# Optimization experiments

Hardware: AMD Instinct MI355X
Metric: run time of the kernel (lower is better)

The kernel has to match this reference:

```python
import math
import jax, jax.numpy as jnp
from jax import lax

D_MODEL = 1024
BATCH = 8
SEQ = 2048
DEPTH = 2

GRID_W = 64
CTX_LEN = 256
N_MIXERS = 2
N_HYENA = (DEPTH + 1) // 2
N_RGLRU = DEPTH // 2
D_FF = 2816
N_MOD = 9
MACARON = 0.5
NORM_EPS = 1e-6
POS_BASE = 10000.0
HY_WIDTH = D_MODEL
HY_SHORT = 3
HY_EMB = 33
HY_BANDS = (HY_EMB - 1) // 2
HY_FILTER_HIDDEN = 64
HY_FAST_DECAY = 0.3
HY_SLOW_DECAY = 1.5
HY_DECAY_TARGET = 1e-2
RG_WIDTH = D_MODEL
RG_HEADS = 4
RG_BLOCK = RG_WIDTH // RG_HEADS
RG_CONV = 4
RG_C = 8.0


F32 = jnp.float32


def rmsnorm(x, g):
    xf = x.astype(F32)
    y = xf * lax.rsqrt(jnp.mean(xf * xf, axis=-1, keepdims=True) + NORM_EPS)
    return (y * g.astype(F32)).astype(x.dtype)


def modulate(x, shift, scale):
    return x * (1 + scale) + shift


def dwconv(u, w, b):
    K = w.shape[0]
    L = u.shape[1]
    lo = (K - 1) // 2
    hi = K - 1 - lo
    up = jnp.pad(u, ((0, 0), (lo, hi), (0, 0)))
    out = b
    for k in range(K):
        out = out + up[:, k:k + L] * w[k]
    return out


def grid_pos_embed(L):
    rows = L // GRID_W
    row = jnp.repeat(jnp.arange(rows, dtype=F32), GRID_W)
    col = jnp.tile(jnp.arange(GRID_W, dtype=F32), rows)
    quarter = D_MODEL // 4
    omega = POS_BASE ** (-jnp.arange(quarter, dtype=F32) / quarter)
    def emb(p):
        ang = p[:, None] * omega[None]
        return jnp.concatenate([jnp.sin(ang), jnp.cos(ang)], axis=-1)
    return jnp.concatenate([emb(row), emb(col)], axis=-1)


def ffn_sublayer(x, shift, scale, gate, g_pre, g_post, w1, w3, w2):
    h = modulate(rmsnorm(x, g_pre), shift, scale)
    y = (jax.nn.silu(h @ w1) * (h @ w3)) @ w2
    return x + MACARON * gate * rmsnorm(y, g_post)


def hyena_filters(L, fw0, fb0, fw1, fb1, fw2, fb2, freq, fwout):
    t = jnp.linspace(0.0, 1.0, L, dtype=F32)[:, None]
    w = 2.0 * math.pi * jnp.arange(L, dtype=F32)[:, None] / L
    f = jnp.linspace(1e-4, HY_BANDS - 1, HY_BANDS, dtype=F32)[None]
    phase = f * w
    z = jnp.concatenate([t, jnp.cos(phase), -jnp.sin(phase)], axis=-1)
    hdn = jnp.sin(freq[0] * (z @ fw0 + fb0))
    hdn = jnp.sin(freq[1] * (hdn @ fw1 + fb1))
    hdn = jnp.sin(freq[2] * (hdn @ fw2 + fb2))
    filt = (hdn @ fwout).astype(F32)
    max_decay = math.log(HY_DECAY_TARGET) / HY_FAST_DECAY
    min_decay = math.log(HY_DECAY_TARGET) / HY_SLOW_DECAY
    deltas = jnp.abs(jnp.linspace(min_decay, max_decay, HY_WIDTH, dtype=F32))
    decay = jnp.exp(-t * deltas[None])
    return filt[:, :HY_WIDTH] * decay, filt[:, HY_WIDTH:] * decay


def bidir_long_conv(u, h_fwd, h_bwd, bias):
    L = u.shape[1]
    filt_circ = jnp.concatenate([h_fwd, jnp.zeros_like(h_fwd[:1]), h_bwd[:0:-1]], axis=0)
    k_f = jnp.fft.rfft(filt_circ, n=2 * L, axis=0)
    uf = u.astype(F32)
    u_f = jnp.fft.rfft(uf, n=2 * L, axis=1)
    y = jnp.fft.irfft(u_f * k_f[None], n=2 * L, axis=1)[:, :L]
    return (y + uf * bias.astype(F32)).astype(u.dtype)


def hyena_mixer(h, w_in, b_in, conv_w, conv_b, fw0, fb0, fw1, fb1, fw2, fb2, freq, fwout,
                filt_bias, w_out, b_out):
    L = h.shape[1]
    u = dwconv(h @ w_in + b_in, conv_w, conv_b)
    x0, x1, v = jnp.split(u, 3, axis=-1)
    h_fwd, h_bwd = hyena_filters(L, fw0, fb0, fw1, fb1, fw2, fb2, freq, fwout)
    y = x0 * bidir_long_conv(x1 * v, h_fwd, h_bwd, filt_bias)
    return y @ w_out + b_out


def rglru_coeffs(xc, wa, ba, wi, bi, lam):
    B, L, R = xc.shape
    xh = xc.reshape(B, L, RG_HEADS, RG_BLOCK)
    r = jax.nn.sigmoid((jnp.einsum('blhi,hij->blhj', xh, wa).reshape(B, L, R) + ba).astype(F32))
    i = jax.nn.sigmoid((jnp.einsum('blhi,hij->blhj', xh, wi).reshape(B, L, R) + bi).astype(F32))
    log_a = -RG_C * r * jax.nn.softplus(-lam.astype(F32))
    a = jnp.exp(log_a)
    b = jnp.sqrt(-jnp.expm1(2.0 * log_a)) * i * xc.astype(F32)
    return a, b


def linear_scan(a, b, h0, reverse):
    if h0 is not None:
        first = -1 if reverse else 0
        b = b.at[:, first].add(a[:, first] * h0)
    def combine(left, right):
        a_l, b_l = left
        a_r, b_r = right
        return a_r * a_l, a_r * b_l + b_r
    _, hs = lax.associative_scan(combine, (a, b), axis=1, reverse=reverse)
    return hs


def rglru_mixer(h_c, h_l, ctx_out, w_in, b_in, conv_w, conv_b, wa, ba, wi, bi, lam, w_out, b_out):
    def project(h):
        u = h @ w_in + b_in
        gate_br, rec_br = jnp.split(u, 2, axis=-1)
        return gate_br, dwconv(rec_br, conv_w, conv_b)
    g_c, xc_c = project(h_c)
    g_l, xc_l = project(h_l)
    y_l = 0.0
    y_c = 0.0
    for d, rev in enumerate((False, True)):
        a_c, b_c = rglru_coeffs(xc_c, wa[d], ba[d], wi[d], bi[d], lam[d])
        hs_c = linear_scan(a_c, b_c, None, rev)
        h_end = hs_c[:, 0] if rev else hs_c[:, -1]
        a_l, b_l = rglru_coeffs(xc_l, wa[d], ba[d], wi[d], bi[d], lam[d])
        y_l = y_l + linear_scan(a_l, b_l, h_end, rev)
        if ctx_out:
            y_c = y_c + hs_c
    out_l = ((y_l * jax.nn.gelu(g_l)) @ w_out + b_out).astype(h_l.dtype)
    out_c = ((y_c * jax.nn.gelu(g_c)) @ w_out + b_out).astype(h_c.dtype) if ctx_out else None
    return out_l, out_c


def setup_inputs(seed: int = 0) -> dict:
    key = jax.random.key(seed)
    ks = iter(jax.random.split(key, 64))
    def nrm(shape, scale):
        return jax.random.normal(next(ks), shape, F32) * scale
    D, F, R = D_MODEL, D_FF, RG_WIDTH
    H3 = 3 * HY_WIDTH
    FO = HY_FILTER_HIDDEN
    a_init = jax.random.uniform(next(ks), (N_RGLRU, 2, R), F32, 0.9, 0.999) ** (1.0 / RG_C)
    return {
        "x": nrm((BATCH, SEQ, D), 1.0),
        "c": nrm((BATCH, D), 1.0),
        "ctx": nrm((BATCH, CTX_LEN, D), 1.0),
        "c_ctx": nrm((D,), 1.0),
        "ada_w": nrm((DEPTH, D, N_MOD * D), D ** -0.5),
        "ada_b": nrm((DEPTH, N_MOD * D), 0.01),
        "norm_g": 1.0 + nrm((DEPTH, 6, D), 0.05),
        "ffn_w1": nrm((DEPTH, 2, D, F), D ** -0.5),
        "ffn_w3": nrm((DEPTH, 2, D, F), D ** -0.5),
        "ffn_w2": nrm((DEPTH, 2, F, D), F ** -0.5),
        "hy_w_in": nrm((N_HYENA, D, H3), D ** -0.5),
        "hy_b_in": nrm((N_HYENA, H3), 0.01),
        "hy_conv_w": nrm((N_HYENA, HY_SHORT, H3), HY_SHORT ** -0.5),
        "hy_conv_b": nrm((N_HYENA, H3), 0.01),
        "hy_fw0": nrm((N_HYENA, HY_EMB, FO), HY_EMB ** -0.5),
        "hy_fb0": nrm((N_HYENA, FO), 0.1),
        "hy_fw1": nrm((N_HYENA, FO, FO), FO ** -0.5),
        "hy_fb1": nrm((N_HYENA, FO), 0.1),
        "hy_fw2": nrm((N_HYENA, FO, FO), FO ** -0.5),
        "hy_fb2": nrm((N_HYENA, FO), 0.1),
        "hy_freq": 1.0 + nrm((N_HYENA, 3, FO), 0.05),
        "hy_fwout": nrm((N_HYENA, FO, 2 * HY_WIDTH), FO ** -0.5),
        "hy_filt_bias": nrm((N_HYENA, HY_WIDTH), 1.0),
        "hy_w_out": nrm((N_HYENA, HY_WIDTH, D), HY_WIDTH ** -0.5),
        "hy_b_out": nrm((N_HYENA, D), 0.01),
        "rg_w_in": nrm((N_RGLRU, D, 2 * R), D ** -0.5),
        "rg_b_in": nrm((N_RGLRU, 2 * R), 0.01),
        "rg_conv_w": nrm((N_RGLRU, RG_CONV, R), RG_CONV ** -0.5),
        "rg_conv_b": nrm((N_RGLRU, R), 0.01),
        "rg_wa": nrm((N_RGLRU, 2, RG_HEADS, RG_BLOCK, RG_BLOCK), RG_BLOCK ** -0.5),
        "rg_ba": nrm((N_RGLRU, 2, R), 0.01),
        "rg_wi": nrm((N_RGLRU, 2, RG_HEADS, RG_BLOCK, RG_BLOCK), RG_BLOCK ** -0.5),
        "rg_bi": nrm((N_RGLRU, 2, R), 0.01),
        "rg_lam": jnp.log(a_init) - jnp.log1p(-a_init),
        "rg_w_out": nrm((N_RGLRU, R, D), R ** -0.5),
        "rg_b_out": nrm((N_RGLRU, D), 0.01),
    }


def reference(x, c, ctx, c_ctx, ada_w, ada_b, norm_g, ffn_w1, ffn_w3, ffn_w2,
              hy_w_in, hy_b_in, hy_conv_w, hy_conv_b, hy_fw0, hy_fb0, hy_fw1, hy_fb1,
              hy_fw2, hy_fb2, hy_freq, hy_fwout, hy_filt_bias, hy_w_out, hy_b_out,
              rg_w_in, rg_b_in, rg_conv_w, rg_conv_b, rg_wa, rg_ba, rg_wi, rg_bi, rg_lam,
              rg_w_out, rg_b_out):
    L = x.shape[1]
    x = x + grid_pos_embed(L).astype(x.dtype)[None]
    s = ctx
    for i in range(DEPTH):
        kind = i % N_MIXERS
        j = i // N_MIXERS
        last = i == DEPTH - 1
        ctx_out = not last
        ctx_in = ctx_out or kind == 1
        g = norm_g[i]
        mod_l = jnp.split((jax.nn.silu(c) @ ada_w[i] + ada_b[i])[:, None, :], N_MOD, axis=-1)
        x = ffn_sublayer(x, mod_l[0], mod_l[1], mod_l[2], g[0], g[1],
                         ffn_w1[i, 0], ffn_w3[i, 0], ffn_w2[i, 0])
        if ctx_in:
            mod_c = jnp.split(jax.nn.silu(c_ctx) @ ada_w[i] + ada_b[i], N_MOD, axis=-1)
            s = ffn_sublayer(s, mod_c[0], mod_c[1], mod_c[2], g[0], g[1],
                             ffn_w1[i, 0], ffn_w3[i, 0], ffn_w2[i, 0])
            h_c = modulate(rmsnorm(s, g[2]), mod_c[3], mod_c[4])
        h_l = modulate(rmsnorm(x, g[2]), mod_l[3], mod_l[4])
        if kind == 0:
            hp = (hy_w_in[j], hy_b_in[j], hy_conv_w[j], hy_conv_b[j], hy_fw0[j], hy_fb0[j],
                  hy_fw1[j], hy_fb1[j], hy_fw2[j], hy_fb2[j], hy_freq[j], hy_fwout[j],
                  hy_filt_bias[j], hy_w_out[j], hy_b_out[j])
            y_l = hyena_mixer(h_l, *hp)
            y_c = hyena_mixer(h_c, *hp) if ctx_out else None
        else:
            y_l, y_c = rglru_mixer(h_c, h_l, ctx_out, rg_w_in[j], rg_b_in[j], rg_conv_w[j],
                                   rg_conv_b[j], rg_wa[j], rg_ba[j], rg_wi[j], rg_bi[j],
                                   rg_lam[j], rg_w_out[j], rg_b_out[j])
        x = x + mod_l[5] * rmsnorm(y_l, g[3])
        x = ffn_sublayer(x, mod_l[6], mod_l[7], mod_l[8], g[4], g[5],
                         ffn_w1[i, 1], ffn_w3[i, 1], ffn_w2[i, 1])
        if ctx_out:
            s = s + mod_c[5] * rmsnorm(y_c, g[3])
            s = ffn_sublayer(s, mod_c[6], mod_c[7], mod_c[8], g[4], g[5],
                             ffn_w1[i, 1], ffn_w3[i, 1], ffn_w2[i, 1])
    return x
```

## Files before the change

### kernel.hip

```cpp
#include <hip/hip_runtime.h>
#include <hip/hip_cooperative_groups.h>
#include <cstdio>
#include <cstdint>
namespace cg = cooperative_groups;

#define LAS __attribute__((address_space(3)))
typedef unsigned short bf16_t;
typedef short bf16x8 __attribute__((ext_vector_type(8)));
typedef float f32x4 __attribute__((ext_vector_type(4)));
typedef float f32x2 __attribute__((ext_vector_type(2)));
typedef unsigned u32x4 __attribute__((ext_vector_type(4)));
typedef unsigned u32x2 __attribute__((ext_vector_type(2)));

constexpr int T_ALL = 18432, T_LAT = 16384, DM = 1024, FF = 2816, SEQ = 2048, CTXL = 256, NB = 8;
constexpr int LDS_MAIN = 131072;
constexpr int LDS_BYTES = LDS_MAIN + 16;
constexpr int NPHASE = 26;
#define REPEAT_MASK 0u
constexpr size_t OFF_XS = 0;
constexpr size_t OFF_Y = OFF_XS + 8388608;
constexpr size_t OFF_H = OFF_Y + 37748736;
constexpr size_t OFF_BIG = OFF_H + 37748736;
constexpr size_t OFF_W = OFF_BIG + 113246208;
constexpr size_t OFF_MOD = OFF_W + 42991616;
constexpr size_t OFF_EXTRA = OFF_MOD + 663552;
constexpr size_t OFF_SP8 = OFF_EXTRA + 75497472;
constexpr size_t OFF_BAR = OFF_SP8 + 8192;
constexpr size_t WS_END = OFF_BAR + 16384;
constexpr size_t W_13_0 = 0, W_2_0 = 5767168, W_13_1 = 8650752, W_2_1 = 14417920, W_MIX = 17301504;
constexpr size_t W_HYIN = W_MIX, W_HYOUT = W_MIX + 3145728;
constexpr size_t W_RGIN = W_MIX, W_GATE = W_MIX + 2097152, W_RGOUT = W_MIX + 3145728;
constexpr size_t OFF_FILT = OFF_EXTRA;
constexpr size_t OFF_FILTC = OFF_EXTRA + 8388608;
constexpr size_t OFF_YP = OFF_EXTRA + 16777216;

#define PARG const __attribute__((address_space(4))) Params&
struct Params { const float* in[36]; float* out; unsigned char* ws; int ph_lo, ph_hi; };

__device__ __forceinline__ float bf2f(unsigned v) { return __uint_as_float(v << 16); }
__device__ __forceinline__ unsigned f2bf(float f) { unsigned u = __float_as_uint(f); u += 0x7FFFu + ((u >> 16) & 1u); return u >> 16; }
__device__ __forceinline__ unsigned pack2(float lo, float hi) { return f2bf(lo) | (f2bf(hi) << 16); }
__device__ __forceinline__ unsigned cvt_pk_bf16(float lo, float hi) { unsigned r; asm volatile("v_cvt_pk_bf16_f32 %0, %1, %2" : "=v"(r) : "v"(lo), "v"(hi)); return r; }
__device__ __forceinline__ float sigmoidf_(float x) { return __builtin_amdgcn_rcpf(1.0f + __expf(-x)); }
__device__ __forceinline__ float siluf_(float x) { return x * __builtin_amdgcn_rcpf(1.0f + __expf(-x)); }
__device__ __forceinline__ float geluf_(float x) { const float u = 0.7978845608f * (x + 0.044715f * x * x * x); const float e = __expf(2.0f * u); const float t = 1.0f - 2.0f * __builtin_amdgcn_rcpf(e + 1.0f); return 0.5f * x * (1.0f + t); }
__device__ __forceinline__ float wave_sum(float v) {
#pragma unroll
    for (int o = 32; o > 0; o >>= 1) v += __shfl_xor(v, o, 64);
    return v;
}

namespace pg8 {
constexpr int BM = 256, BK = 64, HALF = 128, HTB = HALF * BK * 2, NXCD = 8, WGM = 8;
__host__ __device__ __forceinline__ int lds_byte(int r, int c) { const int st = (r >> 4) * 2 + (c >> 5), rr = r & 15, cc = c & 31, ob = rr * 64 + cc * 2; return st * 1024 + (ob ^ (((ob >> 9) & 1) << 5)); }
__host__ __device__ __forceinline__ void stage_rc(int b, int& R, int& C) { const int st = b / 1024, sb = b % 1024, swz = sb ^ (((sb >> 9) & 1) << 5); R = (st >> 1) * 16 + swz / 64; C = (st & 1) * 32 + (swz % 64) / 2; }
__host__ __device__ __forceinline__ int perm32(int rho) { const int n = rho >> 4, i = rho & 15; return 8 * (i >> 2) + 4 * n + (i & 3); }
struct Unit { int pm, pn, ks, nt, koff; };
struct Gemm { const bf16_t* A; const bf16_t* Bt; int M, N, K, lda, ldb, agrp, agoff; };
struct StaticOrder {
    int nM, nN, nwg, G, c, nctx, KS, ntt;
    __device__ void init(int M_main, int N, int K, int G_, int c_, int ctx_panels, int ks_) { nM = M_main / BM; nN = N / BM; nwg = nM * nN; G = G_; c = c_; nctx = ctx_panels; KS = ks_; ntt = K / BK; }
    __device__ bool next(int i, Unit& u) const {
        const long L = (long)i * G + c;
        if (L >= nwg) {
            int e = (int)(L - nwg); if (e >= nctx * nN * KS) return false;
            u.ks = e % KS; e /= KS; u.pn = e % nN; u.pm = 64 + e / nN; u.nt = ntt / KS; u.koff = u.ks * u.nt * BK; return true;
        }
        int wgid = (int)L; { const int q = nwg / NXCD, r = nwg % NXCD, xcd = wgid % NXCD, off = wgid / NXCD; wgid = (xcd < r ? xcd * (q + 1) : r * (q + 1) + (xcd - r) * q) + off; }
        const int nig = WGM * nN, gid = wgid / nig, fm = gid * WGM, gsz = (nM - fm) < WGM ? (nM - fm) : WGM;
        u.pm = fm + ((wgid % nig) % gsz); u.pn = (wgid % nig) / gsz; u.ks = 0; u.nt = ntt; u.koff = 0; return true;
    }
};

template <class Epi>
__device__ __forceinline__ void gemm_phase(LAS unsigned char* lds, const Gemm g, const StaticOrder& S, const Epi& E) {
    const int tid = threadIdx.x, wid = __builtin_amdgcn_readfirstlane(tid >> 6), lane = tid & 63, wr = wid >> 2, wc = wid & 3, fr = lane & 15, fq = lane >> 4;
    unsigned voffA[2], voffB[2];
#pragma unroll
    for (int i = 0; i < 2; ++i) { int R, C; stage_rc(tid * 16 + i * 8192, R, C); const int Rb = Epi::PERM ? ((R & ~31) + perm32(R & 31)) : R;
        voffA[i] = (unsigned)(R * g.lda + C) * 2u; voffB[i] = (unsigned)(Rb * g.ldb + C) * 2u; }
    const size_t kstep = (size_t)(BK * 2);
    const size_t hstepA = (size_t)HALF * g.lda * 2, hstepB = (size_t)HALF * g.ldb * 2;
    const size_t tstepA = 2 * hstepA, tstepB = 2 * hstepB;
    const unsigned ldsw = (unsigned)wid * 1024u;
    const int aoff = lds_byte(wr * 64 + fr, fq * 8), boff = lds_byte(wc * 32 + fr, fq * 8);
#define PG8_SA(b, h) (((b) * 2 + (h)) * HTB)
#define PG8_SB(b, h) ((4 + (b) * 2 + (h)) * HTB)
#define PG8_STAGE(bufoff, gbase, voff) do { _Pragma("unroll") for (int _i = 0; _i < 2; ++_i) \
        __builtin_amdgcn_global_load_lds((const unsigned*)((const char*)(gbase) + (voff)[_i]), (LAS unsigned*)(lds + (bufoff) + ldsw + _i * 8192), 16, 0, 0); } while (0)
#define PG8_LDA(dst, b, h) do { _Pragma("unroll") for (int m = 0; m < 4; ++m) _Pragma("unroll") for (int k = 0; k < 2; ++k) dst[m][k] = *(const LAS bf16x8*)(lds + PG8_SA(b, h) + aoff + m * 2048 + k * 1024); } while (0)
#define PG8_LDB(dst, b, h) do { _Pragma("unroll") for (int n = 0; n < 2; ++n) _Pragma("unroll") for (int k = 0; k < 2; ++k) dst[n][k] = *(const LAS bf16x8*)(lds + PG8_SB(b, h) + boff + n * 2048 + k * 1024); } while (0)
#define PG8_MMA(ai, bj, At, Bt) do { __builtin_amdgcn_s_setprio(1); _Pragma("unroll") for (int m = 0; m < 4; ++m) _Pragma("unroll") for (int n = 0; n < 2; ++n) _Pragma("unroll") for (int k = 0; k < 2; ++k) \
        acc[ai][bj][m][n] = __builtin_amdgcn_mfma_f32_16x16x32_bf16(Bt[n][k], At[m][k], acc[ai][bj][m][n], 0, 0, 0); __builtin_amdgcn_s_setprio(0); } while (0)
#define PG8_WAIT_V(n) asm volatile("s_waitcnt vmcnt(" #n ")" ::: "memory")
#define PG8_WAIT_L(n) asm volatile("s_waitcnt lgkmcnt(" #n ")" ::: "memory")
#define PG8_BAR __builtin_amdgcn_s_barrier()
#define PG8_SCHED __builtin_amdgcn_sched_barrier(0)
#define PG8_UA(u) ((const char*)g.A + (size_t)(u).pm * tstepA + (size_t)((u).pn / g.agrp) * (size_t)g.agoff * 2 + (size_t)(u).koff * 2)
#define PG8_UB(u) ((const char*)g.Bt + (size_t)(u).pn * tstepB + (size_t)(u).koff * 2)
    Unit cur, nxt; int ui = 0;
    if (!S.next(0, cur)) return;
    f32x4 acc[2][2][4][2];
#pragma unroll
    for (int a = 0; a < 2; ++a)
#pragma unroll
        for (int b = 0; b < 2; ++b)
#pragma unroll
            for (int m = 0; m < 4; ++m)
#pragma unroll
                for (int n = 0; n < 2; ++n) acc[a][b][m][n] = (f32x4){0.f, 0.f, 0.f, 0.f};
    bf16x8 At[4][2], B0[2][2], B1[2][2];
    const char* cA = PG8_UA(cur); const char* cB = PG8_UB(cur);
    PG8_STAGE(PG8_SB(0, 0), cB, voffB); PG8_STAGE(PG8_SA(0, 0), cA, voffA); PG8_STAGE(PG8_SB(0, 1), cB + hstepB, voffB); PG8_STAGE(PG8_SA(0, 1), cA + hstepA, voffA);
    if (wr == 1) PG8_BAR;
    PG8_WAIT_V(4); PG8_BAR;
    PG8_STAGE(PG8_SB(1, 0), cB + kstep, voffB); PG8_STAGE(PG8_SA(1, 0), cA + kstep, voffA); PG8_STAGE(PG8_SB(1, 1), cB + hstepB + kstep, voffB);
    PG8_WAIT_V(6); PG8_BAR;
    for (;;) {
        const bool has_next = S.next(ui + 1, nxt);
        const char* nA = has_next ? PG8_UA(nxt) : cA; const char* nB = has_next ? PG8_UB(nxt) : cB;
        const int nt = cur.nt;
        for (int t = 0; t < nt; t += 2) {
            const bool last = (t == nt - 2);
            const char* a1 = cA + (size_t)(t + 1) * kstep;
            const char* a2 = last ? nA : cA + (size_t)(t + 2) * kstep; const char* b2 = last ? nB : cB + (size_t)(t + 2) * kstep;
            const char* a3 = a2 + kstep; const char* b3 = b2 + kstep;
            PG8_LDB(B0, 0, 0); PG8_SCHED; PG8_LDA(At, 0, 0); PG8_STAGE(PG8_SA(1, 1), a1 + hstepA, voffA);
            PG8_WAIT_L(8); PG8_BAR; PG8_WAIT_L(0); PG8_MMA(0, 0, At, B0); PG8_BAR; PG8_SCHED;
            PG8_LDB(B1, 0, 1); PG8_STAGE(PG8_SB(0, 0), b2, voffB);
            PG8_BAR; PG8_WAIT_L(0); PG8_MMA(0, 1, At, B1); PG8_BAR;
            PG8_LDA(At, 0, 1); PG8_STAGE(PG8_SA(0, 0), a2, voffA);
            PG8_BAR; PG8_WAIT_L(0); PG8_MMA(1, 0, At, B0); PG8_BAR; PG8_SCHED;
            PG8_STAGE(PG8_SB(0, 1), b2 + hstepB, voffB);
            PG8_WAIT_V(6); PG8_BAR; PG8_MMA(1, 1, At, B1); PG8_BAR;
            PG8_LDB(B0, 1, 0); PG8_SCHED; PG8_LDA(At, 1, 0); PG8_STAGE(PG8_SA(0, 1), a2 + hstepA, voffA);
            PG8_WAIT_L(8); PG8_BAR; PG8_WAIT_L(0); PG8_MMA(0, 0, At, B0); PG8_BAR; PG8_SCHED;
            PG8_LDB(B1, 1, 1); PG8_STAGE(PG8_SB(1, 0), b3, voffB);
            PG8_BAR; PG8_WAIT_L(0); PG8_MMA(0, 1, At, B1); PG8_BAR;
            PG8_LDA(At, 1, 1); PG8_STAGE(PG8_SA(1, 0), a3, voffA);
            PG8_BAR; PG8_WAIT_L(0); PG8_MMA(1, 0, At, B0); PG8_BAR; PG8_SCHED;
            PG8_STAGE(PG8_SB(1, 1), b3 + hstepB, voffB);
            PG8_WAIT_V(6); PG8_BAR; PG8_MMA(1, 1, At, B1); PG8_BAR;
        }
        E(acc, cur, wr, wc, fr, fq);
        if (!has_next) break;
#pragma unroll
        for (int a = 0; a < 2; ++a)
#pragma unroll
            for (int b = 0; b < 2; ++b)
#pragma unroll
                for (int m = 0; m < 4; ++m)
#pragma unroll
                    for (int n = 0; n < 2; ++n) acc[a][b][m][n] = (f32x4){0.f, 0.f, 0.f, 0.f};
        cur = nxt; cA = nA; cB = nB; ++ui;
    }
    PG8_WAIT_V(0);
    if (wr == 0) PG8_BAR;
    PG8_BAR;
#undef PG8_SA
#undef PG8_SB
#undef PG8_STAGE
#undef PG8_LDA
#undef PG8_LDB
#undef PG8_MMA
#undef PG8_WAIT_V
#undef PG8_WAIT_L
#undef PG8_BAR
#undef PG8_SCHED
#undef PG8_UA
#undef PG8_UB
}

struct EpiSwiglu {
    static constexpr bool PERM = true;
    bf16_t* O;
    __device__ __forceinline__ void operator()(const f32x4 (&acc)[2][2][4][2], const Unit& u, int wr, int wc, int fr, int fq) const {
        const int row0 = u.pm * BM + wr * 64 + fr, col0 = u.pn * 128 + wc * 32 + 8 * fq;
#pragma unroll
        for (int ai = 0; ai < 2; ++ai)
#pragma unroll
            for (int m = 0; m < 4; ++m) {
                bf16_t* rowp = O + (size_t)(row0 + ai * HALF + m * 16) * FF + col0;
                float v[8];
#pragma unroll
                for (int n = 0; n < 2; ++n)
#pragma unroll
                    for (int j = 0; j < 4; ++j) v[n * 4 + j] = siluf_(acc[ai][0][m][n][j]) * acc[ai][1][m][n][j];
                u32x4 w; w.x = cvt_pk_bf16(v[0], v[1]); w.y = cvt_pk_bf16(v[2], v[3]); w.z = cvt_pk_bf16(v[4], v[5]); w.w = cvt_pk_bf16(v[6], v[7]);
                *(u32x4*)rowp = w;
            }
    }
};
struct EpiBf16 {
    static constexpr bool PERM = true;
    bf16_t* O; int ldc; const float* cbias; const float* rbias; int split_cols; size_t split_stride; bf16_t* P;
// ... 261 lines not shown
#pragma unroll 16
        for (int e = 0; e < 64; ++e) { const float wv = W2[e * 64 + lane]; a0 += hB[(w * 2) * 64 + e] * wv; a1 += hB[(w * 2 + 1) * 64 + e] * wv; }
        __syncthreads();
        hA[(w * 2) * 64 + lane] = sinf(f0 * a0); hA[(w * 2 + 1) * 64 + lane] = sinf(f0 * a1);
    }
    __syncthreads();
    const float min_decay = -3.0701134573253945f, max_decay = -15.350567286626973f;
#pragma unroll 1
    for (int q = 0; q < 4; ++q) {
        const int n = tid + 512 * q;
        float acc[16];
#pragma unroll
        for (int i = 0; i < 16; ++i) acc[i] = 0.f;
#pragma unroll 1
        for (int e0 = 0; e0 < 64; e0 += 32) {
            float wv[32];
#pragma unroll
            for (int e = 0; e < 32; ++e) wv[e] = fwout[(e0 + e) * 2048 + n];
#pragma unroll
            for (int e = 0; e < 32; ++e)
#pragma unroll
                for (int i = 0; i < 16; ++i) acc[i] += hA[i * 64 + e0 + e] * wv[e];
        }
        const int c = n & 1023; const bool bwd = n >= 1024;
        const float delta = fabsf(min_decay + (float)c * ((max_decay - min_decay) / 1023.0f));
        bf16_t* dst = FT + (size_t)c * ldq;
#pragma unroll
        for (int i = 0; i < 16; ++i) {
            const int k = k0 + i;
            const float tk = (float)k / (float)(L - 1);
            const float val = acc[i] * __expf(-tk * delta);
            if (!bwd) dst[(L - 1) - k] = (bf16_t)f2bf(val);
            else if (k >= 1) dst[(L - 1) + k] = (bf16_t)f2bf(val);
        }
        if (k0 == 0 && !bwd) dst[2 * L - 1] = 0;
    }
    __syncthreads();
}
__device__ __forceinline__ void filter_phase(PARG p, LAS unsigned char* lds) {
    for (int item = (int)gridDim.x - 1 - (int)blockIdx.x; item < 144; item += gridDim.x) {
        if (item < 128) filter_item(p, lds, SEQ, item * 16, (bf16_t*)(p.ws + OFF_FILT), 4096);
        else filter_item(p, lds, CTXL, (item - 128) * 16, (bf16_t*)(p.ws + OFF_FILTC), 512);
    }
}

struct EwArgs { int init; int has_h; int nrows; float coef; int lres, gate_i, gpost_i; int lh, gpre_i, shift_i, scale_i; int nks; };
__device__ __forceinline__ void ew_phase(PARG p, const EwArgs a) {
    const int lane = threadIdx.x & 63, wv = threadIdx.x >> 6;
    const float* MOD = (const float*)(p.ws + OFF_MOD);
    const float* NG = p.in[6];
    const bf16_t* Y = (const bf16_t*)(p.ws + OFF_Y);
    bf16_t* H = (bf16_t*)(p.out);
    for (int row = blockIdx.x * 8 + wv; row < a.nrows; row += gridDim.x * 8) {
        const int midx = row < T_LAT ? (row >> 11) : 8;
        bf16_t* xp = (bf16_t*)(p.ws + OFF_H) + (size_t)row * DM;
        f32x4 x[4], g[4], sh[4], scl[4];
        if (a.has_h) {
#pragma unroll
            for (int q = 0; q < 4; ++q) {
                const int col = q * 256 + lane * 4;
                g[q] = *(const f32x4*)(NG + ((size_t)a.lh * 6 + a.gpre_i) * DM + col);
                sh[q] = *(const f32x4*)(MOD + ((size_t)a.lh * 9 + midx) * 9216 + a.shift_i * DM + col);
                scl[q] = *(const f32x4*)(MOD + ((size_t)a.lh * 9 + midx) * 9216 + a.scale_i * DM + col);
            }
        }
        if (a.init) {
            if (row < T_LAT) {
                const int t = row & (SEQ - 1); const float pr = (float)(t >> 6), pc = (float)(t & 63);
#pragma unroll
                for (int q = 0; q < 4; ++q) {
                    const int col = q * 256 + lane * 4;
                    f32x4 v = *(const f32x4*)(p.in[0] + (size_t)row * DM + col);
#pragma unroll
                    for (int j = 0; j < 4; ++j) {
                        const int d = col + j, i = d & 255;
                        const float om = __expf(-(float)i * (9.210340371976184f / 256.0f));
                        const float ang = ((d < 512) ? pr : pc) * om;
                        v[j] += ((d >> 8) & 1) ? __cosf(ang) : __sinf(ang);
                    }
                    x[q] = v;
                }
            } else {
#pragma unroll
                for (int q = 0; q < 4; ++q) x[q] = *(const f32x4*)(p.in[2] + (size_t)(row - T_LAT) * DM + q * 256 + lane * 4);
            }
        } else {
            f32x4 y[4], gt[4], gp[4]; u32x2 yr[4]; float ss = 0.f;
#pragma unroll
            for (int q = 0; q < 4; ++q) {
                const int col = q * 256 + lane * 4;
                { const u32x2 xv = *(const u32x2*)(xp + col); x[q] = (f32x4){bf2f(xv.x & 0xffffu), bf2f(xv.x >> 16), bf2f(xv.y & 0xffffu), bf2f(xv.y >> 16)}; }
                yr[q] = *(const u32x2*)(Y + (size_t)row * DM + col);
                gt[q] = *(const f32x4*)(MOD + ((size_t)a.lres * 9 + midx) * 9216 + a.gate_i * DM + col);
                gp[q] = *(const f32x4*)(NG + ((size_t)a.lres * 6 + a.gpost_i) * DM + col);
            }
#pragma unroll
            for (int q = 0; q < 4; ++q) {
                y[q] = (f32x4){bf2f(yr[q].x & 0xffffu), bf2f(yr[q].x >> 16), bf2f(yr[q].y & 0xffffu), bf2f(yr[q].y >> 16)};
                if (row >= T_LAT) for (int k = 0; k + 1 < a.nks; ++k) {
                    const u32x2 pr2 = *(const u32x2*)((const bf16_t*)(p.ws + OFF_YP) + ((size_t)k * 2048 + (row - T_LAT)) * DM + q * 256 + lane * 4);
                    y[q] = y[q] + (f32x4){bf2f(pr2.x & 0xffffu), bf2f(pr2.x >> 16), bf2f(pr2.y & 0xffffu), bf2f(pr2.y >> 16)};
                }
#pragma unroll
                for (int j = 0; j < 4; ++j) ss += y[q][j] * y[q][j];
            }
            ss = wave_sum(ss);
            const float r = a.coef * rsqrtf(ss * (1.0f / DM) + 1e-6f);
#pragma unroll
            for (int q = 0; q < 4; ++q) x[q] = x[q] + (r * gt[q]) * (y[q] * gp[q]);
        }
        if (!a.has_h) {
#pragma unroll
            for (int q = 0; q < 4; ++q) *(f32x4*)(p.out + (size_t)row * DM + q * 256 + lane * 4) = x[q];
        } else {
#pragma unroll
            for (int q = 0; q < 4; ++q) { u32x2 w; w.x = pack2(x[q][0], x[q][1]); w.y = pack2(x[q][2], x[q][3]); *(u32x2*)(xp + q * 256 + lane * 4) = w; }
        }
        if (a.has_h) {
            float ss = 0.f;
#pragma unroll
            for (int q = 0; q < 4; ++q)
#pragma unroll
                for (int j = 0; j < 4; ++j) ss += x[q][j] * x[q][j];
            ss = wave_sum(ss);
            const float r = rsqrtf(ss * (1.0f / DM) + 1e-6f);
#pragma unroll
            for (int q = 0; q < 4; ++q) {
                const int col = q * 256 + lane * 4;
                const f32x4 h = (x[q] * r) * g[q] * (scl[q] + 1.0f) + sh[q];
                u32x2 w; w.x = pack2(h[0], h[1]); w.y = pack2(h[2], h[3]);
                *(u32x2*)(H + (size_t)row * DM + col) = w;
            }
        }
    }
}

template <int L>
__device__ __forceinline__ void longconv_channel(PARG p, LAS unsigned char* lds, int c) {
    constexpr int NBLK = L / 64, NCOL = NBLK * 8, FLEN = 2 * L, CSTRIDE = FLEN * 2 + 32, ZSTRIDE = 144;
    constexpr int Z_OFF = 8 * CSTRIDE;
    constexpr int MB = (L == SEQ) ? 4 : 1, CBW = (L == SEQ) ? 2 : 1;
    static_assert(Z_OFF + NCOL * ZSTRIDE <= LDS_MAIN, "lds");
    const int tid = threadIdx.x, wid = tid >> 6, lane = tid & 63, fr = lane & 15, fq = lane >> 4;
    const int tok0 = (L == SEQ) ? 0 : T_LAT;
    const bf16_t* UT = (const bf16_t*)(p.ws + OFF_BIG);
    const bf16_t* FT = (L == SEQ) ? (const bf16_t*)(p.ws + OFF_FILT) + (size_t)c * 4096 : (const bf16_t*)(p.ws + OFF_FILTC) + (size_t)c * 512;
    bf16_t* YT = (bf16_t*)(p.ws + OFF_Y);
    const float* cw = p.in[12]; const float* cb = p.in[13];
    for (int v = tid; v < FLEN / 8; v += 512) *(LAS u32x4*)(lds + v * 16) = *(const u32x4*)(FT + v * 8);
    {
        const float w10 = cw[0 * 3072 + 1024 + c], w11 = cw[1 * 3072 + 1024 + c], w12 = cw[2 * 3072 + 1024 + c], b1 = cb[1024 + c];
        const float w20 = cw[0 * 3072 + 2048 + c], w21 = cw[1 * 3072 + 2048 + c], w22 = cw[2 * 3072 + 2048 + c], b2 = cb[2048 + c];
        const bf16_t* r1 = UT + (size_t)(1024 + c) * T_ALL + tok0; const bf16_t* r2 = UT + (size_t)(2048 + c) * T_ALL + tok0;
        for (int g = tid; g < NB * L / 8; g += 512) {
            const int b = g / (L / 8), t0 = (g % (L / 8)) * 8;
            const size_t o = (size_t)b * L + t0;
            const u32x4 a = *(const u32x4*)(r1 + o); const u32x4 bq = *(const u32x4*)(r2 + o);
            float x1[10], x2[10];
            x1[0] = t0 > 0 ? bf2f(r1[o - 1]) : 0.f; x2[0] = t0 > 0 ? bf2f(r2[o - 1]) : 0.f;
            x1[9] = t0 + 8 < L ? bf2f(r1[o + 8]) : 0.f; x2[9] = t0 + 8 < L ? bf2f(r2[o + 8]) : 0.f;
#pragma unroll
            for (int j = 0; j < 4; ++j) { x1[1 + 2 * j] = bf2f(a[j] & 0xffffu); x1[2 + 2 * j] = bf2f(a[j] >> 16); x2[1 + 2 * j] = bf2f(bq[j] & 0xffffu); x2[2 + 2 * j] = bf2f(bq[j] >> 16); }
            float z[8];
#pragma unroll
            for (int j = 0; j < 8; ++j) z[j] = (b1 + w10 * x1[j] + w11 * x1[j + 1] + w12 * x1[j + 2]) * (b2 + w20 * x2[j] + w21 * x2[j + 1] + w22 * x2[j + 2]);
            u32x4 w; w.x = pack2(z[0], z[1]); w.y = pack2(z[2], z[3]); w.z = pack2(z[4], z[5]); w.w = pack2(z[6], z[7]);
            *(LAS u32x4*)(lds + Z_OFF + ((t0 >> 6) * 8 + b) * ZSTRIDE + (t0 & 63) * 2) = w;
        }
    }
    __syncthreads();
    {
        const LAS unsigned* D = (const LAS unsigned*)lds;
        for (int v = tid; v < FLEN / 8; v += 512) {
            unsigned d[8];
#pragma unroll
            for (int i = 0; i < 8; ++i) d[i] = D[4 * v + i];
#pragma unroll
            for (int j = 1; j < 8; ++j) {
                u32x4 w;
#pragma unroll
                for (int i = 0; i < 4; ++i) w[i] = (j & 1) ? __builtin_amdgcn_alignbyte(d[i + (j + 1) / 2], d[i + (j - 1) / 2], 2) : d[i + j / 2];
                *(LAS u32x4*)(lds + j * CSTRIDE + v * 16) = w;
            }
        }
    }
    __syncthreads();
    const int mb0 = (L == SEQ) ? 0 : (wid & 3), cb0 = (L == SEQ) ? 2 * wid : (wid >> 2);
    f32x4 acc[CBW][MB];
#pragma unroll
    for (int x = 0; x < CBW; ++x)
#pragma unroll
        for (int m = 0; m < MB; ++m) acc[x][m] = (f32x4){0.f, 0.f, 0.f, 0.f};
    const int jj = (7 - fr) & 7;
    const int abase = jj * CSTRIDE + 2 * ((L - 1) - fr - jj + 8 * fq);
    const int ilo = 2 * cb0, ihi = 2 * (cb0 + CBW) - 1;
    if constexpr (L == SEQ) {
        const int col = 16 * cb0 + fr, ib = col >> 3;
        auto getB = [&](int dd, bf16x8 (&o)[2]) {
            const int ip = ib - dd; const bool ok = (ip >= 0) && (ip < NBLK); const int colp = ok ? col - 8 * dd : col;
#pragma unroll
            for (int k = 0; k < 2; ++k) { bf16x8 v = *(const LAS bf16x8*)(lds + Z_OFF + colp * ZSTRIDE + (32 * k + 8 * fq) * 2); if (!ok) v = (bf16x8){0, 0, 0, 0, 0, 0, 0, 0}; o[k] = v; }
        };
        const int d0 = ilo - (NBLK - 1);
        bf16x8 F[6], h0[2], h1[2], bn[2];
        getB(d0 - 2, h0); getB(d0 - 1, h1);
        F[4] = *(const LAS bf16x8*)(lds + abase - 32 * (4 * d0 - 2)); F[5] = *(const LAS bf16x8*)(lds + abase - 32 * (4 * d0 - 1));
#pragma unroll 2
        for (int d = d0; d <= ihi; ++d) {
            F[0] = F[4]; F[1] = F[5];
#pragma unroll
            for (int i = 2; i < 6; ++i) F[i] = *(const LAS bf16x8*)(lds + abase - 32 * (4 * d - 2 + i));
            getB(d, bn);
#pragma unroll
            for (int m = 0; m < 4; ++m) {
                acc[0][m] = __builtin_amdgcn_mfma_f32_16x16x32_bf16(F[m + 2], bn[0], acc[0][m], 0, 0, 0);
                acc[0][m] = __builtin_amdgcn_mfma_f32_16x16x32_bf16(F[m], bn[1], acc[0][m], 0, 0, 0);
                acc[1][m] = __builtin_amdgcn_mfma_f32_16x16x32_bf16(F[m + 2], h0[0], acc[1][m], 0, 0, 0);
                acc[1][m] = __builtin_amdgcn_mfma_f32_16x16x32_bf16(F[m], h0[1], acc[1][m], 0, 0, 0);
            }
            h0[0] = h1[0]; h0[1] = h1[1]; h1[0] = bn[0]; h1[1] = bn[1];
        }
    } else {
    for (int d = ilo - (NBLK - 1); d <= ihi; ++d) {
        bf16x8 af[MB][2];
#pragma unroll
        for (int m = 0; m < MB; ++m)
#pragma unroll
            for (int k = 0; k < 2; ++k) af[m][k] = *(const LAS bf16x8*)(lds + abase + 2 * (-64 * d - 16 * (mb0 + m) + 32 * k));
#pragma unroll
        for (int x = 0; x < CBW; ++x) {
            const int col = 16 * (cb0 + x) + fr, ip = (col >> 3) - d;
            const bool ok = (ip >= 0) && (ip < NBLK);
            const int colp = ok ? col - 8 * d : col;
            bf16x8 bfr[2];
#pragma unroll
            for (int k = 0; k < 2; ++k) {
                bf16x8 v = *(const LAS bf16x8*)(lds + Z_OFF + colp * ZSTRIDE + (32 * k + 8 * fq) * 2);
                if (!ok) v = (bf16x8){0, 0, 0, 0, 0, 0, 0, 0};
                bfr[k] = v;
            }
#pragma unroll
            for (int m = 0; m < MB; ++m)
#pragma unroll
                for (int k = 0; k < 2; ++k) acc[x][m] = __builtin_amdgcn_mfma_f32_16x16x32_bf16(af[m][k], bfr[k], acc[x][m], 0, 0, 0);
        }
    }
    }
    {
        const float w00 = cw[0 * 3072 + c], w01 = cw[1 * 3072 + c], w02 = cw[2 * 3072 + c], b0 = cb[c], fbias = p.in[22][c];
        const bf16_t* r0 = UT + (size_t)c * T_ALL + tok0;
#pragma unroll
        for (int x = 0; x < CBW; ++x)
#pragma unroll
            for (int m = 0; m < MB; ++m) {
                const int col = 16 * (cb0 + x) + fr, i = col >> 3, b = col & 7, r = 16 * (mb0 + m) + 4 * fq, t = 64 * i + r;
                const size_t o = (size_t)b * L + t;
                const u32x2 xr = *(const u32x2*)(r0 + o);
                float xv[6];
                xv[0] = t > 0 ? bf2f(r0[o - 1]) : 0.f; xv[5] = t + 4 < L ? bf2f(r0[o + 4]) : 0.f;
                xv[1] = bf2f(xr.x & 0xffffu); xv[2] = bf2f(xr.x >> 16); xv[3] = bf2f(xr.y & 0xffffu); xv[4] = bf2f(xr.y >> 16);
                const u32x2 zr = *(const LAS u32x2*)(lds + Z_OFF + col * ZSTRIDE + r * 2);
                const float zv[4] = {bf2f(zr.x & 0xffffu), bf2f(zr.x >> 16), bf2f(zr.y & 0xffffu), bf2f(zr.y >> 16)};
                float o4[4];
#pragma unroll
                for (int j = 0; j < 4; ++j) o4[j] = (b0 + w00 * xv[j] + w01 * xv[j + 1] + w02 * xv[j + 2]) * (acc[x][m][j] + fbias * zv[j]);
                u32x2 w; w.x = pack2(o4[0], o4[1]); w.y = pack2(o4[2], o4[3]);
                *(u32x2*)(YT + (size_t)c * T_ALL + tok0 + o) = w;
            }
    }
    __syncthreads();
}
__device__ __forceinline__ void longconv_phase(PARG p, LAS unsigned char* lds) {
    for (int c = blockIdx.x; c < DM; c += gridDim.x) longconv_channel<SEQ>(p, lds, c);
    for (int c = blockIdx.x; c < DM; c += gridDim.x) longconv_channel<CTXL>(p, lds, c);
}

__device__ __forceinline__ void transpose_phase(PARG p, LAS unsigned char* lds) {
    const bf16_t* S = (const bf16_t*)(p.ws + OFF_Y); bf16_t* Dst = (bf16_t*)(p.out);
    LAS bf16_t* t = (LAS bf16_t*)lds;
    const int tid = threadIdx.x;
    for (int item = blockIdx.x; item < 16 * (T_ALL / 64); item += gridDim.x) {
        const int c0 = (item & 15) * 64, t0 = (item >> 4) * 64;
        { const int c = tid >> 3, t8 = (tid & 7) * 8;
          *(LAS u32x4*)(t + c * 72 + t8) = *(const u32x4*)(S + (size_t)(c0 + c) * T_ALL + t0 + t8); }
        __syncthreads();
        { const int tt = tid >> 3, c8 = (tid & 7) * 8;
          unsigned v[8];
#pragma unroll
          for (int j = 0; j < 8; ++j) v[j] = t[(c8 + j) * 72 + tt];
          u32x4 w; w.x = v[0] | (v[1] << 16); w.y = v[2] | (v[3] << 16); w.z = v[4] | (v[5] << 16); w.w = v[6] | (v[7] << 16);
          *(u32x4*)(Dst + (size_t)(t0 + tt) * DM + c0 + c8) = w; }
        __syncthreads();
    }
}

__device__ __forceinline__ void rgconv_phase(PARG p) {
    const bf16_t* R = (const bf16_t*)(p.ws + OFF_BIG + 37748736); bf16_t* XC = (bf16_t*)(p.out);
    const float* cw = p.in[27]; const float* cb = p.in[28];
    for (int it = blockIdx.x * 512 + threadIdx.x; it < T_ALL * 128; it += gridDim.x * 512) {
        const int row = it >> 7, c8 = (it & 127) * 8;
        int t, L;
        if (row < T_LAT) { t = row & (SEQ - 1); L = SEQ; } else { t = (row - T_LAT) & (CTXL - 1); L = CTXL; }
        float o[8];
#pragma unroll
        for (int j = 0; j < 8; ++j) o[j] = cb[c8 + j];
#pragma unroll
        for (int k = 0; k < 4; ++k) {
            const int tt = t + k - 1;
            if (tt >= 0 && tt < L) {
                const u32x4 v = *(const u32x4*)(R + (size_t)(row + k - 1) * DM + c8);
                const f32x4 w0 = *(const f32x4*)(cw + k * DM + c8), w1 = *(const f32x4*)(cw + k * DM + c8 + 4);
#pragma unroll
                for (int j = 0; j < 4; ++j) { const float lo = bf2f(v[j] & 0xffffu), hi = bf2f(v[j] >> 16);
                    o[2 * j] += lo * (j < 2 ? w0[2 * j] : w1[2 * j - 4]); o[2 * j + 1] += hi * (j < 2 ? w0[2 * j + 1] : w1[2 * j - 3]); }
            }
        }
        u32x4 w; w.x = pack2(o[0], o[1]); w.y = pack2(o[2], o[3]); w.z = pack2(o[4], o[5]); w.w = pack2(o[6], o[7]);
        *(u32x4*)(XC + (size_t)row * DM + c8) = w;
    }
}

__device__ __forceinline__ int scan_row(int dir, int b, int q) {
    if (q < CTXL) return T_LAT + b * CTXL + (dir ? (CTXL - 1 - q) : q);
    const int t = q - CTXL; return b * SEQ + (dir ? (SEQ - 1 - t) : t);
}
__device__ __forceinline__ void scan_agg_phase(PARG p) {
    const unsigned* GA0 = (const unsigned*)(p.ws + OFF_BIG + 37748736); const unsigned* GA1 = (const unsigned*)(p.ws + OFF_EXTRA);
    f32x2* AGG = (f32x2*)(p.ws + OFF_Y);
    const int lane = threadIdx.x & 63, wv = threadIdx.x >> 6;
    for (int item = blockIdx.x * 8 + wv; item < 2 * 8 * 36 * 16; item += gridDim.x * 8) {
        const int cg_ = item & 15, k = (item >> 4) % 36, b = ((item >> 4) / 36) & 7, dir = (item >> 4) / 288;
        const int ch = cg_ * 64 + lane;
        const unsigned* GA = dir ? GA1 : GA0;
        const int r0 = scan_row(dir, b, 64 * k); const int step = dir ? -1 : 1;
        float A = 1.f, Bv = 0.f;
#pragma unroll 16
        for (int s = 0; s < 64; ++s) {
            const unsigned v = GA[(size_t)(r0 + step * s) * DM + ch];
            const float a = __expf(bf2f(v & 0xffffu)), bb = bf2f(v >> 16);
            A *= a; Bv = a * Bv + bb;
        }
        AGG[(((size_t)dir * 8 + b) * 36 + k) * DM + ch] = (f32x2){A, Bv};
    }
}
__device__ __forceinline__ void scan_out_phase(PARG p) {
    const unsigned* GA0 = (const unsigned*)(p.ws + OFF_BIG + 37748736); const unsigned* GA1 = (const unsigned*)(p.ws + OFF_EXTRA);
    const f32x2* AGG = (const f32x2*)(p.ws + OFF_Y);
    const bf16_t* G = (const bf16_t*)(p.ws + OFF_BIG);
    bf16_t* H = (bf16_t*)(p.out);
    const int lane = threadIdx.x & 63, wv = threadIdx.x >> 6;
    for (int item = blockIdx.x * 8 + wv; item < 8 * 32 * 16; item += gridDim.x * 8) {
        const int cg_ = item & 15, kl = (item >> 4) & 31, b = item >> 9;
        const int ch = cg_ * 64 + lane;
        float hf = 0.f, hr = 0.f;
        {
            const f32x2* ag0 = AGG + ((size_t)0 * 8 + b) * 36 * DM + ch; const int n0 = 4 + kl;
            const f32x2* ag1 = AGG + ((size_t)1 * 8 + b) * 36 * DM + ch; const int n1 = 4 + (31 - kl);
#pragma unroll 1
            for (int k0 = 0; k0 < 36; k0 += 12) {
                f32x2 v0[12], v1[12];
#pragma unroll
                for (int k = 0; k < 12; ++k) { v0[k] = (k0 + k < n0) ? ag0[(size_t)(k0 + k) * DM] : (f32x2){1.f, 0.f}; v1[k] = (k0 + k < n1) ? ag1[(size_t)(k0 + k) * DM] : (f32x2){1.f, 0.f}; }
#pragma unroll
                for (int k = 0; k < 12; ++k) { hf = v0[k].x * hf + v0[k].y; hr = v1[k].x * hr + v1[k].y; }
            }
            asm volatile("" ::: "memory");
        }
        const int row0 = b * SEQ + kl * 64;
        float hs[64];
#pragma unroll
        for (int s = 0; s < 64; ++s) {
            const unsigned v = GA0[(size_t)(row0 + s) * DM + ch];
            hf = __expf(bf2f(v & 0xffffu)) * hf + bf2f(v >> 16); hs[s] = hf;
        }
#pragma unroll
        for (int s = 63; s >= 0; --s) {
            const unsigned v = GA1[(size_t)(row0 + s) * DM + ch];
            hr = __expf(bf2f(v & 0xffffu)) * hr + bf2f(v >> 16);
            const float g = bf2f(G[(size_t)(row0 + s) * DM + ch]);
            H[(size_t)(row0 + s) * DM + ch] = (bf16_t)(cvt_pk_bf16((hs[s] + hr) * geluf_(g), 0.f) & 0xffffu);
        }
    }
}


#define XB_TMO      128
#define XB_XCNT(j)  (256  + 64 * (j))
#define XB_XSUB(j)  (1280 + 64 * (j))
#define XB_XGEN(j)  (2304 + 64 * (j))
#define XB_TOP      3328
#define XB_TOPGEN   3392
#define XCD_BAR_WORDS 3456
#define XB_SPIN_CAP (1u << 18)
__device__ __forceinline__ unsigned xb_ld(unsigned* p)              { return __hip_atomic_load(p, __ATOMIC_RELAXED, __HIP_MEMORY_SCOPE_AGENT); }
__device__ __forceinline__ unsigned xb_add(unsigned* p, unsigned v) { return __hip_atomic_fetch_add(p, v, __ATOMIC_RELAXED, __HIP_MEMORY_SCOPE_AGENT); }
__device__ __forceinline__ unsigned xb_xcc_id() { return (unsigned)__builtin_amdgcn_s_getreg((3 << 11) | 20) & 0xFu; }
#define XB_SPIN(cond, bar) do { unsigned _sp = 0; while (cond) { __builtin_amdgcn_s_sleep(1); \
    if ((++_sp & 255u) == 0u) { if (xb_ld(&(bar)[XB_TMO])) break; if (_sp > XB_SPIN_CAP) { atomicAdd(&(bar)[XB_TMO], 1u); break; } } } } while (0)
struct XcdBarrier { unsigned* bar; unsigned x; volatile LAS unsigned* st; };
__device__ __forceinline__ XcdBarrier xcd_barrier_post(unsigned* bar, volatile LAS unsigned* st) {
    XcdBarrier b; b.bar = bar; b.x = xb_xcc_id(); b.st = st;
    if (threadIdx.x == 0) (void)xb_add(&bar[XB_XCNT(b.x)], 1u);
    return b;
}
__device__ __forceinline__ void xcd_barrier_complete(unsigned* bar, unsigned x, unsigned& nloc, unsigned& nx) {
    const unsigned G = gridDim.x * gridDim.y * gridDim.z;
    unsigned sum, cnt, mine, sp = 0u;
    for (;;) {
        sum = 0u; cnt = 0u; mine = 0u;
#pragma unroll
        for (unsigned j = 0; j < 16; ++j) { const unsigned c = xb_ld(&bar[XB_XCNT(j)]); sum += c; cnt += (c > 0u) ? 1u : 0u; mine = (j == x) ? c : mine; }
        if (sum == G) break;
        __builtin_amdgcn_s_sleep(1);
        if ((++sp & 255u) == 0u) { if (xb_ld(&bar[XB_TMO])) break; if (sp > XB_SPIN_CAP) { atomicAdd(&bar[XB_TMO], 1u); break; } }
    }
    nloc = mine > 0u ? mine : 1u; nx = cnt > 0u ? cnt : 1u;
}
__device__ __forceinline__ void xcd_barrier(const XcdBarrier& b) {
    asm volatile("s_waitcnt vmcnt(0)" ::: "memory");
    __syncthreads();
    if (threadIdx.x == 0) {
        unsigned* bar = b.bar;
        __builtin_amdgcn_s_waitcnt(0);
        unsigned nloc = b.st[0], nx = b.st[1];
        if (nloc == 0u) { xcd_barrier_complete(bar, b.x, nloc, nx); b.st[0] = nloc; b.st[1] = nx; }
        const unsigned old = xb_add(&bar[XB_XSUB(b.x)], 1u);
        const unsigned gen = old / nloc;
        if (old + 1u == (gen + 1u) * nloc) {
            __builtin_amdgcn_fence(__ATOMIC_RELEASE, "agent");
            asm volatile("s_waitcnt vmcnt(0)" ::: "memory");
            const unsigned og = xb_add(&bar[XB_TOP], 1u);
            const unsigned tg = og / nx;
            if (og + 1u == (tg + 1u) * nx) xb_add(&bar[XB_TOPGEN], 1u);
            else XB_SPIN(xb_ld(&bar[XB_TOPGEN]) == tg, bar);
            __builtin_amdgcn_fence(__ATOMIC_ACQUIRE, "agent");
            xb_add(&bar[XB_XGEN(b.x)], 1u);
            asm volatile("s_waitcnt vmcnt(0)" ::: "memory");
        } else {
            XB_SPIN(xb_ld(&bar[XB_XGEN(b.x)]) == gen, bar);
            __builtin_amdgcn_fence(__ATOMIC_ACQUIRE, "agent");
            asm volatile("s_waitcnt vmcnt(0)" ::: "memory");
        }
    }
    __syncthreads();
}

__device__ __forceinline__ void run_gemm1(PARG p, LAS unsigned char* lds, int s, int M) {
    const bf16_t* W = (const bf16_t*)(p.ws + OFF_W);
    pg8::Gemm g{(const bf16_t*)(p.out), W + (s ? W_13_1 : W_13_0), M, 2 * FF, DM, DM, DM, 1 << 20, 0};
    pg8::StaticOrder S; S.init(T_LAT, g.N, g.K, gridDim.x, blockIdx.x, (M - T_LAT) / 256, 1);
    pg8::EpiSwiglu E{(bf16_t*)(p.ws + OFF_BIG)};
    pg8::gemm_phase(lds, g, S, E);
}
__device__ __forceinline__ void run_gemm2(PARG p, LAS unsigned char* lds, int s, int M) {
    const bf16_t* W = (const bf16_t*)(p.ws + OFF_W);
    pg8::Gemm g{(const bf16_t*)(p.ws + OFF_BIG), W + (s ? W_2_1 : W_2_0), M, DM, FF, FF, FF, 1 << 20, 0};
    pg8::StaticOrder S; S.init(T_LAT, g.N, g.K, gridDim.x, blockIdx.x, (M - T_LAT) / 256, 2);
    pg8::EpiBf16 E{(bf16_t*)(p.ws + OFF_Y), DM, nullptr, nullptr, 0, 0, (bf16_t*)(p.ws + OFF_YP)};
    pg8::gemm_phase(lds, g, S, E);
}

#ifndef PHSEL
#define PHSEL -1
#endif
__device__ __forceinline__ void run_phase(PARG p, LAS unsigned char* lds, int ph) {
    const bf16_t* W = (const bf16_t*)(p.ws + OFF_W);
    switch (ph) {
    case 0: if (PHSEL >= 0 && PHSEL != 0) break; ada_phase(p, lds); filter_phase(p, lds); convert_weights(p, lds, 0, 0, 0); break;
// ... 107 lines not shown
```

Before: 2.267 ms.

## Use hardware bf16 pack, prefetch transpose tiles, and hoist conv loads

pack2 now uses the v_cvt_pk_bf16_f32 instruction instead of software round-to-nearest bit manipulation. The transpose phase now software-prefetches the next tile's global load into registers while the current tile is written through LDS. The RG-LRU conv phase issues all four row loads up front, with out-of-range rows zeroed instead of branched around, and unrolls its outer loop by two. The Hyena longconv z-fill loop is turned into a fixed-trip unrolled loop. Together these aim to raise memory-level parallelism in bandwidth-bound phases and shorten conversion code. The cost is higher register pressure, and hardware rounding of NaN or edge cases may differ slightly from the old software rounding.

```diff
diff --git a/kernel.hip b/kernel.hip
--- a/kernel.hip
+++ b/kernel.hip
@@ -39,8 +39,8 @@
 
 __device__ __forceinline__ float bf2f(unsigned v) { return __uint_as_float(v << 16); }
 __device__ __forceinline__ unsigned f2bf(float f) { unsigned u = __float_as_uint(f); u += 0x7FFFu + ((u >> 16) & 1u); return u >> 16; }
-__device__ __forceinline__ unsigned pack2(float lo, float hi) { return f2bf(lo) | (f2bf(hi) << 16); }
 __device__ __forceinline__ unsigned cvt_pk_bf16(float lo, float hi) { unsigned r; asm volatile("v_cvt_pk_bf16_f32 %0, %1, %2" : "=v"(r) : "v"(lo), "v"(hi)); return r; }
+__device__ __forceinline__ unsigned pack2(float lo, float hi) { return cvt_pk_bf16(lo, hi); }
 __device__ __forceinline__ float sigmoidf_(float x) { return __builtin_amdgcn_rcpf(1.0f + __expf(-x)); }
 __device__ __forceinline__ float siluf_(float x) { return x * __builtin_amdgcn_rcpf(1.0f + __expf(-x)); }
 __device__ __forceinline__ float geluf_(float x) { const float u = 0.7978845608f * (x + 0.044715f * x * x * x); const float e = __expf(2.0f * u); const float t = 1.0f - 2.0f * __builtin_amdgcn_rcpf(e + 1.0f); return 0.5f * x * (1.0f + t); }
@@ -608,7 +608,10 @@
         const float w10 = cw[0 * 3072 + 1024 + c], w11 = cw[1 * 3072 + 1024 + c], w12 = cw[2 * 3072 + 1024 + c], b1 = cb[1024 + c];
         const float w20 = cw[0 * 3072 + 2048 + c], w21 = cw[1 * 3072 + 2048 + c], w22 = cw[2 * 3072 + 2048 + c], b2 = cb[2048 + c];
         const bf16_t* r1 = UT + (size_t)(1024 + c) * T_ALL + tok0; const bf16_t* r2 = UT + (size_t)(2048 + c) * T_ALL + tok0;
-        for (int g = tid; g < NB * L / 8; g += 512) {
+#pragma unroll
+        for (int it = 0; it < (NB * L / 8 + 511) / 512; ++it) {
+            const int g = tid + it * 512;
+            if (g >= NB * L / 8) break;
             const int b = g / (L / 8), t0 = (g % (L / 8)) * 8;
             const size_t o = (size_t)b * L + t0;
             const u32x4 a = *(const u32x4*)(r1 + o); const u32x4 bq = *(const u32x4*)(r2 + o);
@@ -735,10 +738,16 @@
     const bf16_t* S = (const bf16_t*)(p.ws + OFF_Y); bf16_t* Dst = (bf16_t*)(p.out);
     LAS bf16_t* t = (LAS bf16_t*)lds;
     const int tid = threadIdx.x;
-    for (int item = blockIdx.x; item < 16 * (T_ALL / 64); item += gridDim.x) {
+    const int nitem = 16 * (T_ALL / 64);
+    const int lc = tid >> 3, lt8 = (tid & 7) * 8;
+    u32x4 cur = (u32x4){0u, 0u, 0u, 0u};
+    if ((int)blockIdx.x < nitem) { const int c0 = (blockIdx.x & 15) * 64, t0 = (blockIdx.x >> 4) * 64; cur = *(const u32x4*)(S + (size_t)(c0 + lc) * T_ALL + t0 + lt8); }
+    for (int item = blockIdx.x; item < nitem; item += gridDim.x) {
         const int c0 = (item & 15) * 64, t0 = (item >> 4) * 64;
-        { const int c = tid >> 3, t8 = (tid & 7) * 8;
-          *(LAS u32x4*)(t + c * 72 + t8) = *(const u32x4*)(S + (size_t)(c0 + c) * T_ALL + t0 + t8); }
+        const int nx = item + gridDim.x;
+        u32x4 nxt = cur;
+        if (nx < nitem) { const int c1 = (nx & 15) * 64, t1 = (nx >> 4) * 64; nxt = *(const u32x4*)(S + (size_t)(c1 + lc) * T_ALL + t1 + lt8); }
+        *(LAS u32x4*)(t + lc * 72 + lt8) = cur;
         __syncthreads();
         { const int tt = tid >> 3, c8 = (tid & 7) * 8;
           unsigned v[8];
@@ -747,12 +756,14 @@
           u32x4 w; w.x = v[0] | (v[1] << 16); w.y = v[2] | (v[3] << 16); w.z = v[4] | (v[5] << 16); w.w = v[6] | (v[7] << 16);
           *(u32x4*)(Dst + (size_t)(t0 + tt) * DM + c0 + c8) = w; }
         __syncthreads();
+        cur = nxt;
     }
 }
 
 __device__ __forceinline__ void rgconv_phase(PARG p) {
     const bf16_t* R = (const bf16_t*)(p.ws + OFF_BIG + 37748736); bf16_t* XC = (bf16_t*)(p.out);
     const float* cw = p.in[27]; const float* cb = p.in[28];
+#pragma unroll 2
     for (int it = blockIdx.x * 512 + threadIdx.x; it < T_ALL * 128; it += gridDim.x * 512) {
         const int row = it >> 7, c8 = (it & 127) * 8;
         int t, L;
@@ -760,16 +771,20 @@
         float o[8];
 #pragma unroll
         for (int j = 0; j < 8; ++j) o[j] = cb[c8 + j];
+        u32x4 rv[4];
 #pragma unroll
         for (int k = 0; k < 4; ++k) {
-            const int tt = t + k - 1;
-            if (tt >= 0 && tt < L) {
-                const u32x4 v = *(const u32x4*)(R + (size_t)(row + k - 1) * DM + c8);
-                const f32x4 w0 = *(const f32x4*)(cw + k * DM + c8), w1 = *(const f32x4*)(cw + k * DM + c8 + 4);
-#pragma unroll
-                for (int j = 0; j < 4; ++j) { const float lo = bf2f(v[j] & 0xffffu), hi = bf2f(v[j] >> 16);
-                    o[2 * j] += lo * (j < 2 ? w0[2 * j] : w1[2 * j - 4]); o[2 * j + 1] += hi * (j < 2 ? w0[2 * j + 1] : w1[2 * j - 3]); }
-            }
+            const int tt = t + k - 1; const bool ok = (tt >= 0) && (tt < L);
+            rv[k] = *(const u32x4*)(R + (size_t)(ok ? row + k - 1 : row) * DM + c8);
+            if (!ok) rv[k] = (u32x4){0u, 0u, 0u, 0u};
+        }
+#pragma unroll
+        for (int k = 0; k < 4; ++k) {
+            const u32x4 v = rv[k];
+            const f32x4 w0 = *(const f32x4*)(cw + k * DM + c8), w1 = *(const f32x4*)(cw + k * DM + c8 + 4);
+#pragma unroll
+            for (int j = 0; j < 4; ++j) { const float lo = bf2f(v[j] & 0xffffu), hi = bf2f(v[j] >> 16);
+                o[2 * j] += lo * (j < 2 ? w0[2 * j] : w1[2 * j - 4]); o[2 * j + 1] += hi * (j < 2 ? w0[2 * j + 1] : w1[2 * j - 3]); }
         }
         u32x4 w; w.x = pack2(o[0], o[1]); w.y = pack2(o[2], o[3]); w.z = pack2(o[4], o[5]); w.w = pack2(o[6], o[7]);
         *(u32x4*)(XC + (size_t)row * DM + c8) = w;
```

New measurement: 2.261 ms. No clear change (-0.3%).
